# Kernel tuning notes

Hardware: AMD Instinct MI355X
Metric: run time of the kernel (lower is better)

## Reference

```python
import math
import jax, jax.numpy as jnp
from jax import lax
import numpy as np

D_MODEL = 1024
BATCH = 4
SEQ = 4096
DEPTH = 2
DEC_BATCH = 8
DEC_SEQ = 64
PAST_LEN = 1024

CHUNK = 64
DA_HEADS = 4
DA_HEAD_DIM = 64
DA_VDIM = 2 * DA_HEAD_DIM
DA_WIDTH = DA_HEADS * DA_VDIM
ML_HEADS = 4
ML_HEAD_DIM = 64
ML_WIDTH = ML_HEADS * ML_HEAD_DIM
ML_CONV = 4
CM_GROUPS = 4
CM_WIDTH = 256
CM_GROUP_DIM = CM_WIDTH // CM_GROUPS
CM_CHUNK = 128
MIX_WIDTH = DA_WIDTH + ML_WIDTH + CM_WIDTH
SPLIT_SIZES = (DA_WIDTH, DA_WIDTH, DA_WIDTH, ML_WIDTH, ML_WIDTH, ML_WIDTH, ML_HEADS, ML_HEADS, CM_WIDTH, CM_WIDTH)
IN_WIDTH = sum(SPLIT_SIZES)
PEER_HEADS = 8
PEER_KEYS = 128
PEER_EXPERTS = PEER_KEYS * PEER_KEYS
PEER_QDIM = 256
PEER_HALF = PEER_QDIM // 2
PEER_TOPK = 16
PEER_BLOCK = 128
REL_BUCKETS = 32
REL_MAX_DIST = 128
QBLOCK = 128
EPS = 1e-6
NEG_INF = -1e30


def rmsnorm(x, g):
    xf = x.astype(jnp.float32)
    y = xf * lax.rsqrt(jnp.mean(xf * xf, axis=-1, keepdims=True) + EPS)
    return (y * g.astype(jnp.float32)).astype(x.dtype)


def split_proj(p):
    offs = [int(o) for o in np.cumsum(SPLIT_SIZES)[:-1]]
    return jnp.split(p, offs, axis=-1)


def rel_bucket(rel):
    half = REL_BUCKETS // 2
    max_exact = half // 2
    ret = jnp.where(rel > 0, half, 0)
    n = jnp.abs(rel)
    nf = jnp.maximum(n, 1).astype(jnp.float32)
    large = max_exact + (jnp.log(nf / max_exact) / math.log(REL_MAX_DIST / max_exact)
                         * (half - max_exact)).astype(jnp.int32)
    large = jnp.minimum(large, half - 1)
    return ret + jnp.where(n < max_exact, n, large)


def rel_bias(q_pos, k_pos, table):
    b = rel_bucket(k_pos[None, :] - q_pos[:, None])
    return jnp.transpose(table[b], (2, 0, 1)).astype(jnp.float32)


def diff_weights(q, k, bias, mask, lam):
    s = jnp.einsum('bqhcd,bkhcd->bhcqk', q, k).astype(jnp.float32) * (DA_HEAD_DIM ** -0.5)
    s = s + bias[None, :, None]
    if mask is not None:
        s = jnp.where(mask, s, NEG_INF)
    p = jax.nn.softmax(s, axis=-1)
    return p[:, :, 0] - lam * p[:, :, 1]


def diff_attention_prompt(q, k, v, rel_table, lam):
    B, S = q.shape[0], q.shape[1]
    nb = S // QBLOCK
    kk = k.reshape(B, S, DA_HEADS, 2, DA_HEAD_DIM)
    k_pos = jnp.arange(S)
    qb = jnp.moveaxis(q.reshape(B, nb, QBLOCK, DA_HEADS, 2, DA_HEAD_DIM), 1, 0)

    def block(args):
        qi, bi = args
        q_pos = bi * QBLOCK + jnp.arange(QBLOCK)
        mask = (k_pos[None, :] // CHUNK) <= (q_pos[:, None] // CHUNK)
        a = diff_weights(qi, kk, rel_bias(q_pos, k_pos, rel_table), mask, lam)
        return jnp.einsum('bhqk,bkhv->bqhv', a.astype(v.dtype), v)

    o = lax.map(block, (qb, jnp.arange(nb)))
    return jnp.moveaxis(o, 0, 1).reshape(B, S, DA_HEADS, DA_VDIM)


def diff_attention_step(q, k_all, v_all, rel_table, lam, past_len):
    B, L = q.shape[0], q.shape[1]
    K = k_all.shape[1]
    kk = k_all.reshape(B, K, DA_HEADS, 2, DA_HEAD_DIM)
    q_pos = past_len + jnp.arange(L)
    k_pos = jnp.arange(K)
    a = diff_weights(q, kk, rel_bias(q_pos, k_pos, rel_table), None, lam)
    return jnp.einsum('bhqk,bkhv->bqhv', a.astype(v_all.dtype), v_all)


def causal_conv(x, prev, w, b):
    L = x.shape[1]
    xp = jnp.concatenate([prev, x], axis=1)
    y = b
    for i in range(ML_CONV):
        y = y + xp[:, i:i + L] * w[i]
    return y, xp[:, xp.shape[1] - (ML_CONV - 1):]


def mlstm_chunk(state, inp):
    C, n, m = state
    q, k, v, ig, lf = inp
    L = q.shape[2]
    F = jnp.cumsum(lf, axis=-1)
    causal = jnp.tril(jnp.ones((L, L), dtype=bool))
    D = jnp.where(causal, F[..., :, None] - F[..., None, :] + ig[..., None, :], NEG_INF)
    inter = F + m[..., None]
    m_t = jnp.maximum(inter, jnp.max(D, axis=-1))
    Sw = jnp.einsum('bhtd,bhsd->bhts', q, k) * jnp.exp(D - m_t[..., None])
    iw = jnp.exp(inter - m_t)
    num = jnp.einsum('bhts,bhsv->bhtv', Sw, v) + iw[..., None] * jnp.einsum('bhtd,bhdv->bhtv', q, C)
    den = jnp.sum(Sw, axis=-1) + iw * jnp.einsum('bhtd,bhd->bht', q, n)
    h = num / jnp.maximum(jnp.abs(den), jnp.exp(-m_t))[..., None]
    FL = F[..., -1]
    tail = FL[..., None] - F + ig
    m_new = jnp.maximum(FL + m, jnp.max(tail, axis=-1))
    wc = jnp.exp(FL + m - m_new)
    ws = jnp.exp(tail - m_new[..., None])
    C_new = wc[..., None, None] * C + jnp.einsum('bhs,bhsd,bhsv->bhdv', ws, k, v)
    n_new = wc[..., None] * n + jnp.einsum('bhs,bhsd->bhd', ws, k)
    return (C_new, n_new, m_new), h


def peer(x2d, w_q, sub_keys, u_tab, v_tab):
    T = x2d.shape[0]
    Tp = ((T + PEER_BLOCK - 1) // PEER_BLOCK) * PEER_BLOCK
    xb = jnp.pad(x2d, ((0, Tp - T), (0, 0))).reshape(Tp // PEER_BLOCK, PEER_BLOCK, D_MODEL)
    keys = sub_keys.astype(jnp.float32)

    def block(xi):
        q = (xi @ w_q).astype(jnp.float32).reshape(PEER_BLOCK, PEER_HEADS, PEER_QDIM)
        q = q * lax.rsqrt(jnp.mean(q * q, axis=-1, keepdims=True) + EPS)
        q = q.reshape(PEER_BLOCK, PEER_HEADS, 2, PEER_HALF)
        s = jnp.einsum('thcd,hckd->thck', q, keys)
        v1, i1 = lax.top_k(s[:, :, 0], PEER_TOPK)
        v2, i2 = lax.top_k(s[:, :, 1], PEER_TOPK)
        cand = (v1[..., :, None] + v2[..., None, :]).reshape(PEER_BLOCK, PEER_HEADS, PEER_TOPK * PEER_TOPK)
        vs, ci = lax.top_k(cand, PEER_TOPK)
        e = (jnp.take_along_axis(i1, ci // PEER_TOPK, axis=-1) * PEER_KEYS
             + jnp.take_along_axis(i2, ci % PEER_TOPK, axis=-1))
        g = jax.nn.softmax(vs, axis=-1)
        act = jax.nn.gelu(jnp.einsum('thkd,td->thk', u_tab[e], xi).astype(jnp.float32), approximate=False)
        return jnp.einsum('thk,thkd->td', (g * act).astype(v_tab.dtype), v_tab[e])

    y = lax.map(block, xb).reshape(Tp, D_MODEL)
    return y[:T]


def layer(x, past, l, rel_table, norm1_g, w_in, da_lambda, da_subln_g, ml_conv_w, ml_conv_b,
          ml_wq, ml_wk, ml_gate_b, ml_norm_g, ml_skip, cm_norm_g, cm_ws, cm_b, w_out,
          norm2_g, peer_wq, peer_keys, peer_u, peer_v):
    B, L = x.shape[0], x.shape[1]
    f32 = jnp.float32
    lam_init = 0.8 - 0.6 * math.exp(-0.3 * l)
    xn = rmsnorm(x, norm1_g)
    qa, ka, va, mc, mv, mo, mi, mf, cu, cv = split_proj(xn @ w_in)

    q = qa.reshape(B, L, DA_HEADS, 2, DA_HEAD_DIM)
    k_rows = ka.reshape(B, L, DA_HEADS, 2 * DA_HEAD_DIM)
    v_rows = va.reshape(B, L, DA_HEADS, DA_VDIM)
    lp = da_lambda.astype(f32)
    lam = jnp.exp(jnp.sum(lp[0] * lp[1])) - jnp.exp(jnp.sum(lp[2] * lp[3])) + lam_init
    if past is None:
        o_da = diff_attention_prompt(q, k_rows, v_rows, rel_table, lam)
    else:
        past_k, past_v = past[0], past[1]
        k_all = jnp.concatenate([past_k, k_rows], axis=1)
        v_all = jnp.concatenate([past_v, v_rows], axis=1)
        o_da = diff_attention_step(q, k_all, v_all, rel_table, lam, past_k.shape[1])
    o_da = (rmsnorm(o_da, da_subln_g) * (1.0 - lam_init)).reshape(B, L, DA_WIDTH)

    prev = jnp.zeros((B, ML_CONV - 1, ML_WIDTH), x.dtype) if past is None else past[5]
    cc, conv_new = causal_conv(mc, prev, ml_conv_w, ml_conv_b)
    cc = jax.nn.silu(cc)
    cch = cc.reshape(B, L, ML_HEADS, ML_HEAD_DIM)
    qm = jnp.einsum('blhd,hde->bhle', cch, ml_wq).astype(f32)
    km = jnp.einsum('blhd,hde->bhle', cch, ml_wk).astype(f32) * (ML_HEAD_DIM ** -0.5)
    vm = jnp.transpose(mv.reshape(B, L, ML_HEADS, ML_HEAD_DIM), (0, 2, 1, 3)).astype(f32)
    ig = jnp.transpose((mi + ml_gate_b[0]).astype(f32), (0, 2, 1))
    lf = jax.nn.log_sigmoid(jnp.transpose((mf + ml_gate_b[1]).astype(f32), (0, 2, 1)))
    if past is None:
        nc = L // CHUNK
        state0 = (jnp.zeros((B, ML_HEADS, ML_HEAD_DIM, ML_HEAD_DIM), f32),
                  jnp.zeros((B, ML_HEADS, ML_HEAD_DIM), f32),
                  jnp.zeros((B, ML_HEADS), f32))

        def to_chunks(t):
            return jnp.moveaxis(t.reshape(t.shape[:2] + (nc, CHUNK) + t.shape[3:]), 2, 0)

        (C_new, n_new, m_new), hs = lax.scan(
            mlstm_chunk, state0,
            (to_chunks(qm), to_chunks(km), to_chunks(vm), to_chunks(ig), to_chunks(lf)))
        h = jnp.moveaxis(hs, 0, 2).reshape(B, ML_HEADS, L, ML_HEAD_DIM)
    else:
        (C_new, n_new, m_new), h = mlstm_chunk(
            (past[2].astype(f32), past[3].astype(f32), past[4].astype(f32)), (qm, km, vm, ig, lf))
    h = jnp.transpose(h, (0, 2, 1, 3))
    hn = rmsnorm(h, ml_norm_g.reshape(ML_HEADS, ML_HEAD_DIM)).reshape(B, L, ML_WIDTH).astype(x.dtype)
    o_ml = (hn + ml_skip * cc) * jax.nn.sigmoid(mo)

    u = jax.nn.gelu(cu, approximate=False)
    vcm = rmsnorm(jax.nn.gelu(cv, approximate=False), cm_norm_g)
    ws = cm_ws * jnp.tril(jnp.ones((CM_CHUNK, CM_CHUNK), cm_ws.dtype))
    vg = vcm.reshape(B, L, CM_GROUPS, CM_GROUP_DIM)
    if past is None:
        nchunk = L // CM_CHUNK
        vgc = vg.reshape(B, nchunk, CM_CHUNK, CM_GROUPS, CM_GROUP_DIM)
        mixed = jnp.einsum('gts,bnsgd->bntgd', ws, vgc) + cm_b.T[None, None, :, :, None]
        mixed = mixed.reshape(B, L, CM_WIDTH)
    else:
        mixed = jnp.einsum('gts,bsgd->btgd', ws[:, :L, :L], vg) + cm_b[:, :L].T[None, :, :, None]
        mixed = mixed.reshape(B, L, CM_WIDTH)
    o_cm = u * mixed

    x = x + jnp.concatenate([o_da, o_ml, o_cm], axis=-1) @ w_out
# ... rest of the reference not shown
```

## Files before the change

kernel.hip:

```cpp
#include <hip/hip_runtime.h>
#include <hip/hip_cooperative_groups.h>
#include <cstdio>
#include <cstdint>

namespace cg = cooperative_groups;

typedef unsigned short bf16_t;
typedef __attribute__((ext_vector_type(8))) __bf16 bf16x8;
typedef __attribute__((ext_vector_type(2))) __bf16 bf16x2;
typedef __attribute__((ext_vector_type(16))) float f32x16;
typedef __attribute__((ext_vector_type(2))) float f32x2;

#define D_MODEL 1024
#define NTOK 16896
#define NPROMPT 16384
#define SEQ 4096
#define NIN 2816
#define EPS 1e-6f
#define LOG2E 1.4426950408889634f
#define SKEYS 1088
#define NCU_UNITS 1056

constexpr size_t O_Y_P = 0;
constexpr size_t O_Y_S = O_Y_P + 16777216;
// ... 45 lines not shown
constexpr size_t WS_us = al256(WS_vb8 + ((size_t)2*16384*1024));
constexpr size_t WS_vs = al256(WS_us + ((size_t)2*16384*4));
constexpr size_t WS_Kbs = al256(WS_vs + ((size_t)2*16384*4));
constexpr size_t WS_Vts = al256(WS_Kbs + ((size_t)2*8*SKEYS*512*2));
constexpr size_t WS_x = al256(WS_Vts + ((size_t)2*8*4*128*SKEYS*2));
constexpr size_t WS_xn = al256(WS_x + ((size_t)NTOK*1024*4));
constexpr size_t WS_R0 = al256(WS_xn + ((size_t)NTOK*1024*2));
constexpr size_t WS_R0x = WS_R0;
constexpr size_t WS_Qb = al256(WS_R0x + (0));
constexpr size_t WS_Kb = al256(WS_Qb + ((size_t)NTOK*512*2));
constexpr size_t WS_Vt = al256(WS_Kb + ((size_t)NPROMPT*512*2));
constexpr size_t WS_P5 = al256(WS_Vt + ((size_t)16*128*SEQ*2));
constexpr size_t WS_ig = al256(WS_P5 + ((size_t)NTOK*1280*4));
constexpr size_t WS_lf = al256(WS_ig + ((size_t)NTOK*4*4));
constexpr size_t WS_Fc = al256(WS_lf + ((size_t)NTOK*4*4));
constexpr size_t WS_cc = al256(WS_Fc + ((size_t)NTOK*4*4));
constexpr size_t WS_qm = al256(WS_cc + ((size_t)NTOK*256*4));
constexpr size_t WS_km = al256(WS_qm + ((size_t)NTOK*256*4));
constexpr size_t WS_mst = al256(WS_km + ((size_t)NTOK*256*4));
constexpr size_t WS_mnx = al256(WS_mst + (NCU_UNITS*4));
constexpr size_t WS_wcs = al256(WS_mnx + (NCU_UNITS*4));
constexpr size_t WS_FLs = al256(WS_wcs + (NCU_UNITS*4));
constexpr size_t WS_mxt = al256(WS_FLs + (NCU_UNITS*4));
constexpr size_t WS_U = al256(WS_mxt + (NCU_UNITS*4));
constexpr size_t WS_un = al256(WS_U + ((size_t)NCU_UNITS*4096*4));
constexpr size_t WS_Cst = al256(WS_un + ((size_t)NCU_UNITS*64*4));
constexpr size_t WS_nst = al256(WS_Cst + ((size_t)NCU_UNITS*4096*4));
constexpr size_t WS_END_MIXER = al256(WS_nst + ((size_t)NCU_UNITS*64*4));
constexpr size_t WS_qp = al256(WS_R0x + (0));
constexpr size_t WS_sc = al256(WS_qp + ((size_t)NTOK*2048*2));
constexpr size_t WS_eidx = al256(WS_sc + ((size_t)NTOK*2048*4));
constexpr size_t WS_egate = al256(WS_eidx + ((size_t)NTOK*128*4));
constexpr size_t WS_esu = al256(WS_egate + ((size_t)NTOK*128*4));
constexpr size_t WS_END_PEER = al256(WS_esu + ((size_t)NTOK*128*4));
constexpr size_t WS_NEED = WS_END_MIXER > WS_END_PEER ? WS_END_MIXER : WS_END_PEER;

struct Params {
  const float* in[30];
  float* out;
  char* ws;
  __device__ __forceinline__ const float* x_prompt() const { return in[0]; }
  __device__ __forceinline__ const float* x_sample() const { return in[1]; }
  __device__ __forceinline__ const float* cache_k() const { return in[2]; }
  __device__ __forceinline__ const float* cache_v() const { return in[3]; }
  __device__ __forceinline__ const float* w_in() const { return in[9]; }
  __device__ __forceinline__ const float* da_lambda() const { return in[10]; }
  __device__ __forceinline__ const float* rel_table() const { return in[12]; }
  __device__ __forceinline__ const float* w_out() const { return in[23]; }
  __device__ __forceinline__ const float* peer_wq() const { return in[25]; }
  __device__ __forceinline__ const float* peer_keys() const { return in[26]; }
  __device__ __forceinline__ const float* peer_u() const { return in[27]; }
  __device__ __forceinline__ const float* peer_v() const { return in[28]; }
  __device__ __forceinline__ const float* st_c() const { return reinterpret_cast<const float*>(ws + WS_sp) + SP_st_c; }
  __device__ __forceinline__ const float* st_n() const { return reinterpret_cast<const float*>(ws + WS_sp) + SP_st_n; }
  __device__ __forceinline__ const float* st_m() const { return reinterpret_cast<const float*>(ws + WS_sp) + SP_st_m; }
  __device__ __forceinline__ const float* st_conv() const { return reinterpret_cast<const float*>(ws + WS_sp) + SP_st_conv; }
  __device__ __forceinline__ const float* norm1_g() const { return reinterpret_cast<const float*>(ws + WS_sp) + SP_norm1_g; }
  __device__ __forceinline__ const float* da_subln_g() const { return reinterpret_cast<const float*>(ws + WS_sp) + SP_da_subln_g; }
  __device__ __forceinline__ const float* ml_conv_w() const { return reinterpret_cast<const float*>(ws + WS_sp) + SP_ml_conv_w; }
  __device__ __forceinline__ const float* ml_conv_b() const { return reinterpret_cast<const float*>(ws + WS_sp) + SP_ml_conv_b; }
  __device__ __forceinline__ const float* ml_wq() const { return reinterpret_cast<const float*>(ws + WS_sp) + SP_ml_wq; }
  __device__ __forceinline__ const float* ml_wk() const { return reinterpret_cast<const float*>(ws + WS_sp) + SP_ml_wk; }
  __device__ __forceinline__ const float* ml_gate_b() const { return reinterpret_cast<const float*>(ws + WS_sp) + SP_ml_gate_b; }
  __device__ __forceinline__ const float* ml_norm_g() const { return reinterpret_cast<const float*>(ws + WS_sp) + SP_ml_norm_g; }
  __device__ __forceinline__ const float* ml_skip() const { return reinterpret_cast<const float*>(ws + WS_sp) + SP_ml_skip; }
  __device__ __forceinline__ const float* cm_norm_g() const { return reinterpret_cast<const float*>(ws + WS_sp) + SP_cm_norm_g; }
  __device__ __forceinline__ const float* cm_ws() const { return reinterpret_cast<const float*>(ws + WS_sp) + SP_cm_ws; }
// ... 10 lines not shown
  __device__ __forceinline__ bf16_t* keysb() const { return reinterpret_cast<bf16_t*>(ws + WS_keysb); }
  __device__ __forceinline__ unsigned char* ub8() const { return reinterpret_cast<unsigned char*>(ws + WS_ub8); }
  __device__ __forceinline__ unsigned char* vb8() const { return reinterpret_cast<unsigned char*>(ws + WS_vb8); }
  __device__ __forceinline__ float* us() const { return reinterpret_cast<float*>(ws + WS_us); }
  __device__ __forceinline__ float* vs() const { return reinterpret_cast<float*>(ws + WS_vs); }
  __device__ __forceinline__ bf16_t* Kbs() const { return reinterpret_cast<bf16_t*>(ws + WS_Kbs); }
  __device__ __forceinline__ bf16_t* Vts() const { return reinterpret_cast<bf16_t*>(ws + WS_Vts); }
  __device__ __forceinline__ float* x() const { return reinterpret_cast<float*>(ws + WS_x); }
  __device__ __forceinline__ bf16_t* xn() const { return reinterpret_cast<bf16_t*>(ws + WS_xn); }
  __device__ __forceinline__ bf16_t* Qb() const { return reinterpret_cast<bf16_t*>(ws + WS_Qb); }
  __device__ __forceinline__ bf16_t* Kb() const { return reinterpret_cast<bf16_t*>(ws + WS_Kb); }
  __device__ __forceinline__ bf16_t* Vt() const { return reinterpret_cast<bf16_t*>(ws + WS_Vt); }
  __device__ __forceinline__ float* P5() const { return reinterpret_cast<float*>(ws + WS_P5); }
  __device__ __forceinline__ float* ig() const { return reinterpret_cast<float*>(ws + WS_ig); }
  __device__ __forceinline__ float* lf() const { return reinterpret_cast<float*>(ws + WS_lf); }
  __device__ __forceinline__ float* Fc() const { return reinterpret_cast<float*>(ws + WS_Fc); }
  __device__ __forceinline__ float* cc() const { return reinterpret_cast<float*>(ws + WS_cc); }
  __device__ __forceinline__ float* qm() const { return reinterpret_cast<float*>(ws + WS_qm); }
  __device__ __forceinline__ float* km() const { return reinterpret_cast<float*>(ws + WS_km); }
  __device__ __forceinline__ float* mst() const { return reinterpret_cast<float*>(ws + WS_mst); }
  __device__ __forceinline__ float* mnx() const { return reinterpret_cast<float*>(ws + WS_mnx); }
  __device__ __forceinline__ float* wcs() const { return reinterpret_cast<float*>(ws + WS_wcs); }
  __device__ __forceinline__ float* FLs() const { return reinterpret_cast<float*>(ws + WS_FLs); }
  __device__ __forceinline__ float* mxt() const { return reinterpret_cast<float*>(ws + WS_mxt); }
  __device__ __forceinline__ float* U() const { return reinterpret_cast<float*>(ws + WS_U); }
  __device__ __forceinline__ float* un() const { return reinterpret_cast<float*>(ws + WS_un); }
  __device__ __forceinline__ float* Cst() const { return reinterpret_cast<float*>(ws + WS_Cst); }
  __device__ __forceinline__ float* nst() const { return reinterpret_cast<float*>(ws + WS_nst); }
  __device__ __forceinline__ bf16_t* qp() const { return reinterpret_cast<bf16_t*>(ws + WS_qp); }
  __device__ __forceinline__ float* sc() const { return reinterpret_cast<float*>(ws + WS_sc); }
  __device__ __forceinline__ int* eidx() const { return reinterpret_cast<int*>(ws + WS_eidx); }
  __device__ __forceinline__ float* egate() const { return reinterpret_cast<float*>(ws + WS_egate); }
  __device__ __forceinline__ float* esu() const { return reinterpret_cast<float*>(ws + WS_esu); }
};

__device__ __forceinline__ unsigned pack2(float a, float b) {
  f32x2 v = {a, b};
  bf16x2 r = __builtin_convertvector(v, bf16x2);
  return *reinterpret_cast<unsigned*>(&r);
}
__device__ __forceinline__ bf16_t f2bf(float a) { return (bf16_t)(pack2(a, 0.f) & 0xFFFFu); }
__device__ __forceinline__ float bf_lo(unsigned u) { return __uint_as_float(u << 16); }
__device__ __forceinline__ float bf_hi(unsigned u) { return __uint_as_float(u & 0xFFFF0000u); }
__device__ __forceinline__ float gelu_exact(float x) { return 0.5f * x * (1.f + erff(x * 0.70710678118654752f)); }
__device__ __forceinline__ float sigmoidf_(float x) { return 1.f / (1.f + __expf(-x)); }
template <int CTRL>
__device__ __forceinline__ float dpp_f(float v) {
  return __builtin_bit_cast(float, __builtin_amdgcn_update_dpp(0, __builtin_bit_cast(int, v), CTRL, 0xf, 0xf, true));
}
__device__ __forceinline__ float swap16_sum(float x) {
  auto s = __builtin_amdgcn_permlane16_swap(__float_as_uint(x), __float_as_uint(x), false, false);
  return __uint_as_float(s[0]) + __uint_as_float(s[1]);
}
__device__ __forceinline__ float swap32_sum(float x) {
  auto s = __builtin_amdgcn_permlane32_swap(__float_as_uint(x), __float_as_uint(x), false, false);
  return __uint_as_float(s[0]) + __uint_as_float(s[1]);
}
__device__ __forceinline__ float swap16_max(float x) {
  auto s = __builtin_amdgcn_permlane16_swap(__float_as_uint(x), __float_as_uint(x), false, false);
  return fmaxf(__uint_as_float(s[0]), __uint_as_float(s[1]));
}
__device__ __forceinline__ float swap32_max(float x) {
  auto s = __builtin_amdgcn_permlane32_swap(__float_as_uint(x), __float_as_uint(x), false, false);
  return fmaxf(__uint_as_float(s[0]), __uint_as_float(s[1]));
}
__device__ __forceinline__ float row16_sum(float v) {
// ... 301 lines not shown
    __builtin_amdgcn_global_load_lds((const unsigned*)(Ath + (size_t)(8 * j) * lda + (KT) * 64 + cch * 8),           \
                                     (LAS unsigned*)(sA + (BUF) * 16384 + (w * 4 + j) * 1024 + lane * 16), 16, 0, 0); \
    __builtin_amdgcn_global_load_lds((const unsigned*)(Bth + (size_t)(8 * j) * ldb + (KT) * 64 + cch * 8),           \
                                     (LAS unsigned*)(sB + (BUF) * 16384 + (w * 4 + j) * 1024 + lane * 16), 16, 0, 0); \
  }
    GEMM_STAGE(0, 0)
    __syncthreads();
    for (int kt = 0; kt < NK; ++kt) {
      const int buf = kt & 1;
      if (kt + 1 < NK) { GEMM_STAGE(kt + 1, buf ^ 1) }
      const char* cA = sA + buf * 16384;
      const char* cB = sB + buf * 16384;
#pragma unroll
      for (int ks = 0; ks < 4; ++ks) {
        bf16x8 af[2], bfr[2];
#pragma unroll
        for (int i = 0; i < 2; ++i) {
          int row = wm * 64 + i * 32 + lr; int pc = (ks * 2 + lh) ^ ((row >> 1) & 7);
          af[i] = as_bf16x8(*reinterpret_cast<const uint4*>(cA + row * 128 + pc * 16));
        }
#pragma unroll
        for (int j = 0; j < 2; ++j) {
          int row = wn * 64 + j * 32 + lr; int pc = (ks * 2 + lh) ^ ((row >> 1) & 7);
          bfr[j] = as_bf16x8(*reinterpret_cast<const uint4*>(cB + row * 128 + pc * 16));
        }
#pragma unroll
        for (int i = 0; i < 2; ++i)
#pragma unroll
          for (int j = 0; j < 2; ++j)
            acc[i][j] = __builtin_amdgcn_mfma_f32_32x32x16_bf16(af[i], bfr[j], acc[i][j], 0, 0, 0);
      }
      __syncthreads();
    }
    if (EPI != EPI_WIN) {
#pragma unroll
      for (int i = 0; i < 2; ++i)
#pragma unroll
        for (int j = 0; j < 2; ++j)
#pragma unroll
          for (int r = 0; r < 16; ++r) {
            int t = mt * 128 + wm * 64 + i * 32 + (r & 3) + 8 * (r >> 2) + 4 * lh;
            int n = nt * 128 + wn * 64 + j * 32 + lr;
            gemm_store<EPI>(p, l, t, n, acc[i][j][r]);
          }
    } else {
      const int seg = nt >> 2;
#pragma unroll
      for (int i = 0; i < 2; ++i)
#pragma unroll
        for (int j = 0; j < 2; ++j) {
          const int n = nt * 128 + wn * 64 + j * 32 + lr;
          if (nt < 4) {
#pragma unroll
            for (int r = 0; r < 16; ++r) {
              int t = mt * 128 + wm * 64 + i * 32 + (r & 3) + 8 * (r >> 2) + 4 * lh;
              p.Qb()[(size_t)t * 512 + n] = f2bf(acc[i][j][r] * (0.125f * LOG2E));
            }
          } else if (nt < 8) {
            const int n2 = n - 512;
#pragma unroll
            for (int r = 0; r < 16; ++r) {
              int t = mt * 128 + wm * 64 + i * 32 + (r & 3) + 8 * (r >> 2) + 4 * lh;
              float v = acc[i][j][r];
              if (t < NPROMPT) {
                p.out[O_K_P + (size_t)l * (4 * 4096 * 512) + (size_t)t * 512 + n2] = v;
                p.Kb()[(size_t)t * 512 + n2] = f2bf(v);
              } else {
// ... 561 lines not shown
      const int c = s0 >> 5;
      if (rtA < nrt && c <= rtA) mfma32_f32<32>(accA, s_ws + rtA * 32 * 33, 33, 1, s_vg + s0 * 64 + ct * 32, 64, 1, lane);
      if (rtB < nrt && c <= rtB) mfma32_f32<32>(accB, s_ws + rtB * 32 * 33, 33, 1, s_vg + s0 * 64 + ct * 32, 64, 1, lane);
    }
    __syncthreads();
#pragma unroll
    for (int r = 0; r < 16; ++r) {
      const int tr = (r & 3) + 8 * (r >> 2) + 4 * (lane >> 5);
      if (rtA < nrt) s_vg[(rtA * 32 + tr) * 64 + ct * 32 + (lane & 31)] = accA[r];
      if (rtB < nrt) s_vg[(rtB * 32 + tr) * 64 + ct * 32 + (lane & 31)] = accB[r];
    }
    __syncthreads();
    {
      const int ty = tid >> 4, tx = tid & 15;
      if (ty * 8 < L) {
#pragma unroll
        for (int i = 0; i < 8; ++i) {
          const int t = ty * 8 + i;
          const float bb = p.cm_b()[(l * 4 + g) * 128 + t];
          const size_t tg = (size_t)(token0 + t);
          float4 a4 = *reinterpret_cast<const float4*>(s_vg + t * 64 + tx * 4);
          float4 u4 = *reinterpret_cast<const float4*>(p.P5() + tg * 1280 + 768 + g * 64 + tx * 4);
          *reinterpret_cast<uint2*>(p.xn() + tg * 1024 + 768 + g * 64 + tx * 4) =
              make_uint2(pack2(u4.x * (a4.x + bb), u4.y * (a4.y + bb)), pack2(u4.z * (a4.z + bb), u4.w * (a4.w + bb)));
        }
      }
    }
  }
}

__device__ __forceinline__ int mono_key(float v) { int b = __float_as_int(v); return b ^ ((b >> 31) & 0x7FFFFFFF); }
__device__ __forceinline__ float mono_val(int k) { int b = k ^ ((k >> 31) & 0x7FFFFFFF); return __int_as_float(b); }

#define INS16(L, kv)                                   \
  {                                                    \
    int _v = (kv);                                     \
    _Pragma("unroll") for (int _j = 0; _j < 16; ++_j) { \
      int _t = max(L[_j], _v);                         \
      _v = min(L[_j], _v);                             \
      L[_j] = _t;                                      \
    }                                                  \
  }

__device__ __forceinline__ void ph_topk(const Params& p, int l, char* smem, int bid, int nblk) {
  const int tid = tid_opaque(), lane = tid & 63, w = tid >> 6;
  float* s_tile = reinterpret_cast<float*>(smem) + w * (64 * 33);
  int* s_list = reinterpret_cast<int*>(smem + 4 * 64 * 33 * 4) + w * (2 * 16 * 64);
  float* s_ss = reinterpret_cast<float*>(smem + 4 * 64 * 33 * 4 + 4 * 2 * 16 * 64 * 4) + w * 64;
  for (int u = bid * 4 + w; u < 264 * 8; u += nblk * 4) {
    const int tg = u >> 3, h = u & 7;
    const int t0 = tg * 64;
#pragma unroll 2
    for (int i = 0; i < 32; ++i) {
      const int tt = 2 * i + (lane >> 5);
      uint4 qv = *reinterpret_cast<const uint4*>(p.qp() + (size_t)(t0 + tt) * 2048 + h * 256 + (lane & 31) * 8);
      float a0 = bf_lo(qv.x), a1 = bf_hi(qv.x), a2 = bf_lo(qv.y), a3 = bf_hi(qv.y);
      float a4 = bf_lo(qv.z), a5 = bf_hi(qv.z), a6 = bf_lo(qv.w), a7 = bf_hi(qv.w);
      float ss = a0 * a0 + a1 * a1 + a2 * a2 + a3 * a3 + a4 * a4 + a5 * a5 + a6 * a6 + a7 * a7;
      ss = swap16_sum(row16_sum(ss));
      if ((lane & 31) == 0) s_ss[tt] = ss;
    }
    int L1[16], L2[16];
#pragma unroll
    for (int j = 0; j < 16; ++j) { L1[j] = (int)0x80000000; L2[j] = (int)0x80000000; }
#pragma unroll
    for (int c = 0; c < 2; ++c) {
#pragma unroll 1
      for (int ps = 0; ps < 4; ++ps) {
        const float* src = p.sc() + (size_t)t0 * 2048 + h * 256 + c * 128 + ps * 32;
#pragma unroll
        for (int j = 0; j < 8; ++j) {
          int tt = (lane >> 3) + 8 * j, f4 = lane & 7;
          float4 v = *reinterpret_cast<const float4*>(src + (size_t)tt * 2048 + f4 * 4);
          float* d = s_tile + tt * 33 + f4 * 4;
          d[0] = v.x; d[1] = v.y; d[2] = v.z; d[3] = v.w;
        }
#pragma unroll 4
        for (int s = 0; s < 32; ++s) {
          float v = s_tile[lane * 33 + s];
          int key = (mono_key(v) & ~127) | (127 - (ps * 32 + s));
          if (c == 0) INS16(L1, key) else INS16(L2, key)
        }
      }
    }
#pragma unroll
    for (int j = 0; j < 16; ++j) { s_list[(0 * 16 + j) * 64 + lane] = 127 - (L1[j] & 127); s_list[(1 * 16 + j) * 64 + lane] = 127 - (L2[j] & 127); }
    float v1[16], v2[16];
#pragma unroll
    for (int j = 0; j < 16; ++j) { v1[j] = mono_val(L1[j] & ~127); v2[j] = mono_val(L2[j] & ~127); }
    int LC[16];
#pragma unroll
    for (int j = 0; j < 16; ++j) LC[j] = (int)0x80000000;
#pragma unroll
// ... 152 lines not shown
  y2[0] += w2 * __builtin_amdgcn_cvt_pk_f32_fp8(v.x, false);
  y2[1] += w2 * __builtin_amdgcn_cvt_pk_f32_fp8(v.x, true);
  y2[2] += w2 * __builtin_amdgcn_cvt_pk_f32_fp8(v.y, false);
  y2[3] += w2 * __builtin_amdgcn_cvt_pk_f32_fp8(v.y, true);
  y2[4] += w2 * __builtin_amdgcn_cvt_pk_f32_fp8(v.z, false);
  y2[5] += w2 * __builtin_amdgcn_cvt_pk_f32_fp8(v.z, true);
  y2[6] += w2 * __builtin_amdgcn_cvt_pk_f32_fp8(v.w, false);
  y2[7] += w2 * __builtin_amdgcn_cvt_pk_f32_fp8(v.w, true);
}

struct GU { uint4 ur[4]; f32x4 su; };
struct GV { uint4 vr[4]; f32x4 gt; };
#define GREC 384
__device__ __forceinline__ void gload_u(GU& U, const float* rec, int i4, const unsigned char* u8, unsigned loff) {
  const f32x4 ev = *reinterpret_cast<const f32x4*>(rec + i4);
  U.su = *reinterpret_cast<const f32x4*>(rec + 256 + i4);
  const int e0 = __builtin_amdgcn_readfirstlane(__float_as_int(ev.x)), e1 = __builtin_amdgcn_readfirstlane(__float_as_int(ev.y));
  const int e2 = __builtin_amdgcn_readfirstlane(__float_as_int(ev.z)), e3 = __builtin_amdgcn_readfirstlane(__float_as_int(ev.w));
  U.ur[0] = *reinterpret_cast<const uint4*>(u8 + (size_t)e0 * 1024 + loff);
  U.ur[1] = *reinterpret_cast<const uint4*>(u8 + (size_t)e1 * 1024 + loff);
  U.ur[2] = *reinterpret_cast<const uint4*>(u8 + (size_t)e2 * 1024 + loff);
  U.ur[3] = *reinterpret_cast<const uint4*>(u8 + (size_t)e3 * 1024 + loff);
}
__device__ __forceinline__ void gload_v(GV& V, const float* rec, int i4, const unsigned char* v8, unsigned loff) {
  const f32x4 ev = *reinterpret_cast<const f32x4*>(rec + i4);
  V.gt = *reinterpret_cast<const f32x4*>(rec + 128 + i4);
  const int e0 = __builtin_amdgcn_readfirstlane(__float_as_int(ev.x)), e1 = __builtin_amdgcn_readfirstlane(__float_as_int(ev.y));
  const int e2 = __builtin_amdgcn_readfirstlane(__float_as_int(ev.z)), e3 = __builtin_amdgcn_readfirstlane(__float_as_int(ev.w));
  V.vr[0] = *reinterpret_cast<const uint4*>(v8 + (size_t)e0 * 1024 + loff);
  V.vr[1] = *reinterpret_cast<const uint4*>(v8 + (size_t)e1 * 1024 + loff);
  V.vr[2] = *reinterpret_cast<const uint4*>(v8 + (size_t)e2 * 1024 + loff);
  V.vr[3] = *reinterpret_cast<const uint4*>(v8 + (size_t)e3 * 1024 + loff);
}
__device__ __forceinline__ void gstep(GU& U, GV& V, const uint4* xl, f32x2* y2, const float* nrec, int ni4,
                                      const unsigned char* u8, const unsigned char* v8, unsigned loff, int lane) {
  f32x2 x2[8];
  {
    const uint4 xa = xl[0], xb = xl[1];
    x2[0] = f32x2{bf_lo(xa.x), bf_hi(xa.x)}; x2[1] = f32x2{bf_lo(xa.y), bf_hi(xa.y)};
    x2[2] = f32x2{bf_lo(xa.z), bf_hi(xa.z)}; x2[3] = f32x2{bf_lo(xa.w), bf_hi(xa.w)};
    x2[4] = f32x2{bf_lo(xb.x), bf_hi(xb.x)}; x2[5] = f32x2{bf_lo(xb.y), bf_hi(xb.y)};
    x2[6] = f32x2{bf_lo(xb.z), bf_hi(xb.z)}; x2[7] = f32x2{bf_lo(xb.w), bf_hi(xb.w)};
  }
  float d[4], su[4];
#pragma unroll
  for (int q = 0; q < 4; ++q) { d[q] = dot16_fp8v(x2, U.ur[q]); su[q] = U.su[q]; }
  gload_u(U, nrec, ni4, u8, loff);
#pragma unroll
  for (int q = 0; q < 4; ++q) d[q] = wave_sum(d[q]) * su[q];
  float dv = d[0]; dv = (lane == 1) ? d[1] : dv; dv = (lane == 2) ? d[2] : dv; dv = (lane == 3) ? d[3] : dv;
  const float av = gelu_exact(dv);
#pragma unroll
  for (int q = 0; q < 4; ++q) {
    const float act = __int_as_float(__builtin_amdgcn_readlane(__float_as_int(av), q));
    axpy16_fp8v(y2, V.gt[q] * act, V.vr[q]);
  }
  gload_v(V, nrec, ni4, v8, loff);
}
__device__ __forceinline__ void gsort_token(const Params& p, int t, float* rec, int lane) {
  const int e0 = p.eidx()[(size_t)t * 128 + lane], e1 = p.eidx()[(size_t)t * 128 + 64 + lane];
  const float g0 = p.egate()[(size_t)t * 128 + lane], g1 = p.egate()[(size_t)t * 128 + 64 + lane];
  const float q0 = p.esu()[(size_t)t * 128 + lane], q1 = p.esu()[(size_t)t * 128 + 64 + lane];
  int base = 0;
#pragma unroll 4
  for (int s = 0; s < 16; ++s) {
    const unsigned long long m0 = __ballot((e0 >> 10) == s), m1 = __ballot((e1 >> 10) == s);
    const int c0 = __popcll(m0), c1 = __popcll(m1);
    const int p0 = base + (int)__builtin_amdgcn_mbcnt_hi((unsigned)(m0 >> 32), __builtin_amdgcn_mbcnt_lo((unsigned)m0, 0));
    const int p1 = base + c0 + (int)__builtin_amdgcn_mbcnt_hi((unsigned)(m1 >> 32), __builtin_amdgcn_mbcnt_lo((unsigned)m1, 0));
    if ((e0 >> 10) == s) { rec[p0] = __int_as_float(e0); rec[128 + p0] = g0; rec[256 + p0] = q0; }
    if ((e1 >> 10) == s) { rec[p1] = __int_as_float(e1); rec[128 + p1] = g1; rec[256 + p1] = q1; }
    base += c0 + c1;
  }
}
__device__ __forceinline__ void gload_x(const Params& p, int t, uint4* xl, int lane) {
  xl[0] = *reinterpret_cast<const uint4*>(p.xn() + (size_t)t * 1024 + lane * 16);
  xl[1] = *reinterpret_cast<const uint4*>(p.xn() + (size_t)t * 1024 + lane * 16 + 8);
}
template <bool LAST>
__device__ __forceinline__ void gstore_x(const Params& p, int l, int t, const f32x2* y2, int lane) {
  float* xr = p.x() + (size_t)t * 1024 + lane * 16;
  float4 a[4];
  float ss = 0.f;
#pragma unroll
  for (int j = 0; j < 4; ++j) {
    a[j] = reinterpret_cast<float4*>(xr)[j];
    a[j].x += y2[2 * j].x; a[j].y += y2[2 * j].y; a[j].z += y2[2 * j + 1].x; a[j].w += y2[2 * j + 1].y;
    ss += a[j].x * a[j].x + a[j].y * a[j].y + a[j].z * a[j].z + a[j].w * a[j].w;
  }
  ss = wave_sum(ss);
  const float r = rsqrtf(ss * (1.f / 1024.f) + EPS);
// ... 32 lines not shown
      float ai = pre[0]; ai = lane == 1 ? pre[1] : ai; ai = lane == 2 ? pre[2] : ai; ai = lane == 3 ? pre[3] : ai;
      float f = pre[4]; f = lane == 1 ? pre[5] : f; f = lane == 2 ? pre[6] : f; f = lane == 3 ? pre[7] : f;
      p.ig()[(size_t)t * 4 + lane] = ai + p.ml_gate_b()[(l + 1) * 8 + lane];
      const float z = f + p.ml_gate_b()[(l + 1) * 8 + 4 + lane];
      p.lf()[(size_t)t * 4 + lane] = fminf(z, 0.f) - log1pf(expf(-fabsf(z)));
    }
  }
}

template <bool LAST>
__device__ __forceinline__ void ph_gather2(const Params& p, int l, char* smem, int bid, int nblk) {
  const int tid = tid_opaque(), lane = tid & 63, w = tid >> 6;
  const unsigned char* u8 = p.ub8() + (size_t)l * 16384 * 1024;
  const unsigned char* v8 = p.vb8() + (size_t)l * 16384 * 1024;
  const unsigned loff = (unsigned)lane * 16u;
  float* rec = reinterpret_cast<float*>(smem) + w * (GT * GREC);
  uint4* xl = reinterpret_cast<uint4*>(smem + 4 * GT * GREC * 4) + (w * GT * 64 + lane) * 2;
  const int rot = (bid & 7) * 4;
  const int nwaves = nblk * 4, wg = bid * 4 + w;
  const int nfull = (NTOK / (nwaves * GT)) * nwaves;
  for (int grp = wg; grp < nfull; grp += nwaves) {
    const int t0 = grp * GT;
    int lane_s = lane; asm volatile("" : "+v"(lane_s));
#pragma unroll 1
    for (int ti = 0; ti < GT; ++ti) {
      gload_x(p, t0 + ti, xl + ti * 128, lane_s);
      gsort_token(p, t0 + ti, rec + ti * GREC, lane_s);
    }
    f32x2 y2[GT][8];
#pragma unroll
    for (int ti = 0; ti < GT; ++ti)
#pragma unroll
      for (int i = 0; i < 8; ++i) y2[ti][i] = f32x2{0.f, 0.f};
    GU U; GV V;
    gload_u(U, rec, (rot & 31) * 4, u8, loff);
    gload_v(V, rec, (rot & 31) * 4, v8, loff);
#pragma unroll 1
    for (int b = 0; b < 32; ++b) {
      const int bo = ((b + rot) & 31) * 4, bn = ((b + 1 + rot) & 31) * 4;
      gstep(U, V, xl + 0 * 128, y2[0], rec + 1 * GREC, bo, u8, v8, loff, lane);
      __builtin_amdgcn_sched_barrier(0);
      gstep(U, V, xl + 1 * 128, y2[1], rec + 2 * GREC, bo, u8, v8, loff, lane);
      __builtin_amdgcn_sched_barrier(0);
      gstep(U, V, xl + 2 * 128, y2[2], rec + 3 * GREC, bo, u8, v8, loff, lane);
      __builtin_amdgcn_sched_barrier(0);
      gstep(U, V, xl + 3 * 128, y2[3], rec, bn, u8, v8, loff, lane);
    }
    int lane_e = lane; asm volatile("" : "+v"(lane_e));
#pragma unroll
    for (int ti = 0; ti < GT; ++ti) gstore_x<LAST>(p, l, t0 + ti, y2[ti], lane_e);
  }
  float* ysum = reinterpret_cast<float*>(smem + 4 * GT * GREC * 4 + 4 * GT * 2048);
  for (int t = nfull * GT + bid; t < NTOK; t += nblk) {
    f32x2 y2[8];
    gload_x(p, t, xl, lane);
#pragma unroll
    for (int i = 0; i < 8; ++i) y2[i] = f32x2{0.f, 0.f};
    gsort_token(p, t, rec, lane);
    GU U; GV V;
    gload_u(U, rec, (w * 8) * 4, u8, loff);
    gload_v(V, rec, (w * 8) * 4, v8, loff);
#pragma unroll 1
    for (int b = 0; b < 8; ++b) gstep(U, V, xl, y2, rec, (w * 8 + ((b + 1) & 7)) * 4, u8, v8, loff, lane);
    __syncthreads();
#pragma unroll
    for (int i = 0; i < 8; ++i) { ysum[w * 1024 + lane * 16 + 2 * i] = y2[i].x; ysum[w * 1024 + lane * 16 + 2 * i + 1] = y2[i].y; }
    __syncthreads();
    if (w == 0) {
#pragma unroll
      for (int i = 0; i < 8; ++i) {
        y2[i].x += ysum[1024 + lane * 16 + 2 * i] + ysum[2048 + lane * 16 + 2 * i] + ysum[3072 + lane * 16 + 2 * i];
        y2[i].y += ysum[1024 + lane * 16 + 2 * i + 1] + ysum[2048 + lane * 16 + 2 * i + 1] + ysum[3072 + lane * 16 + 2 * i + 1];
      }
      gstore_x<LAST>(p, l, t, y2, lane);
    }
  }
}

#define XB_TMO      128
// ... 93 lines not shown
#if PROBE == 7 || PROBE == 20
  GSYNC();
  ph_cmlp(PP(false), L, smem, BN);
#endif
  GSYNC();
  ph_mlU(PP(false), L, smem, BN);
#if PROBE == 9 || PROBE == 20
  GSYNC();
  ph_mlU(PP(false), L, smem, BN);
#endif
  GSYNC();
  ph_mlscan(PP(false), L, BN);
#if PROBE == 10 || PROBE == 20
  GSYNC();
  ph_mlscan(PP(false), L, BN);
#endif
  GSYNC();
  ph_mlout(PP(false), L, smem, BN);
#if PROBE == 6 || PROBE == 20
  GSYNC();
  ph_mlout(PP(false), L, smem, BN);
#endif
  GSYNC();
  ph_gemm<EPI_WOUT>(PP(false), L, smem, BN);
  GSYNC();
  ph_rmsnorm<1>(PP(false), L, BN);
  GSYNC();
  ph_gemm<EPI_PQ>(PP(false), L, smem, BN);
#if PROBE == 2
  GSYNC();
  ph_gemm<EPI_PQ>(PP(false), L, smem, BN);
#endif
  GSYNC();
  ph_gemm<EPI_SC>(PP(false), L, smem, BN);
#if PROBE == 3
  GSYNC();
  ph_gemm<EPI_SC>(PP(false), L, smem, BN);
#endif
  GSYNC();
  ph_topk(PP(false), L, smem, BN);
#if PROBE == 5
  GSYNC();
  ph_topk(PP(false), L, smem, BN);
#endif
  GSYNC();
  ph_gather2<(L == 1)>(PP(false), L, smem, BN);
  GSYNC();
}

__global__ void __launch_bounds__(256, 2) mega_kernel(Params p) {
  __shared__ __attribute__((aligned(16))) char smem[SMEM_BYTES];
  __shared__ uint4 xb_words;
  cg::grid_group grid = cg::this_grid();
  const int bid = blockIdx.x, nblk = gridDim.x;
  if (threadIdx.x == 0) xb_words = make_uint4(0u, 0u, 0u, 0u);
  __syncthreads();
  XcdBarrier xb = xcd_barrier_post(reinterpret_cast<unsigned*>(p.ws), (volatile LAS unsigned*)&xb_words);
  grid.sync();
  ph_prep(PP(true), smem, BN);
#if PROBE == 12
  GSYNC();
  ph_prep(PP(true), smem, BN);
#endif
  GSYNC();
  layer_phases<0>(p, smem, xb, bid, nblk);
  layer_phases<1>(p, smem, xb, bid, nblk);
}

static inline size_t align_up(size_t v, size_t a) { return (v + a - 1) / a * a; }

extern "C" void kernel_launch(void* const* d_in, const int* in_sizes, int n_in, void* d_out, int out_size, void* d_ws,
                              size_t ws_size, hipStream_t stream) {
// ... 21 lines not shown
```

Measured before the change: 3.149 ms.

## Fuse PEER score GEMM into query epilogue, interleave gather steps, faster GELU/top-k

The PEER query GEMM epilogue now stages each bf16 query tile in LDS and multiplies it right away by the matching 128-key block, writing scores directly. This removes the separate score GEMM phase, its grid sync and the query reload. The same epilogue writes per-tile partial sums of squares so top-k no longer recomputes query norms. Top-k insertion now uses a med3-style network, and the gather loop processes two tokens per step with paired cross-lane reductions. It also swaps exact erf GELU for an Abramowitz-Stegun approximation, which adds small numerical error.

```diff
diff --git a/kernel.hip b/kernel.hip
--- a/kernel.hip
+++ b/kernel.hip
@@ -101,7 +101,8 @@
 constexpr size_t WS_eidx = al256(WS_sc + ((size_t)NTOK*2048*4));
 constexpr size_t WS_egate = al256(WS_eidx + ((size_t)NTOK*128*4));
 constexpr size_t WS_esu = al256(WS_egate + ((size_t)NTOK*128*4));
-constexpr size_t WS_END_PEER = al256(WS_esu + ((size_t)NTOK*128*4));
+constexpr size_t WS_ssp = al256(WS_esu + ((size_t)NTOK*128*4));
+constexpr size_t WS_END_PEER = al256(WS_ssp + ((size_t)NTOK*32*4));
 constexpr size_t WS_NEED = WS_END_MIXER > WS_END_PEER ? WS_END_MIXER : WS_END_PEER;
 
 struct Params {
@@ -178,6 +179,7 @@
   __device__ __forceinline__ int* eidx() const { return reinterpret_cast<int*>(ws + WS_eidx); }
   __device__ __forceinline__ float* egate() const { return reinterpret_cast<float*>(ws + WS_egate); }
   __device__ __forceinline__ float* esu() const { return reinterpret_cast<float*>(ws + WS_esu); }
+  __device__ __forceinline__ float* ssp() const { return reinterpret_cast<float*>(ws + WS_ssp); }
 };
 
 __device__ __forceinline__ unsigned pack2(float a, float b) {
@@ -545,7 +547,83 @@
       }
       __syncthreads();
     }
-    if (EPI != EPI_WIN) {
+    if (EPI == EPI_PQ) {
+      int lane_q = lane; asm volatile("" : "+v"(lane_q));
+      const int lr = lane_q & 31, lh = lane_q >> 5;
+      char* sA2 = smem;
+      char* sB2 = smem + 32768;
+      const bf16_t* kg = p.keysb() + ((size_t)l * 16 + nt) * 128 * 128;
+#pragma unroll
+      for (int jj = 0; jj < 8; ++jj) {
+        const int I = w * 8 + jj;
+        const int row = I * 4 + (lane_q >> 4);
+        const int cch = (lane_q & 15) ^ (row & 15);
+        __builtin_amdgcn_global_load_lds((const unsigned*)(kg + (size_t)row * 128 + cch * 8),
+                                         (LAS unsigned*)(sB2 + I * 1024 + lane_q * 16), 16, 0, 0);
+      }
+#pragma unroll
+      for (int i = 0; i < 2; ++i) {
+        float rs[16];
+#pragma unroll
+        for (int r = 0; r < 16; ++r) rs[r] = 0.f;
+#pragma unroll
+        for (int j = 0; j < 2; ++j) {
+          const int n = wn * 64 + j * 32 + lr;
+#pragma unroll
+          for (int r = 0; r < 16; ++r) {
+            const int row = wm * 64 + i * 32 + (r & 3) + 8 * (r >> 2) + 4 * lh;
+            const float v = acc[i][j][r];
+            rs[r] += v * v;
+            *reinterpret_cast<bf16_t*>(sA2 + row * 256 + (((n >> 3) ^ (row & 15)) * 16) + (n & 7) * 2) = f2bf(v);
+          }
+        }
+#pragma unroll
+        for (int r = 0; r < 16; ++r) {
+          const float s = swap16_sum(row16_sum(rs[r]));
+          if (lr == 0) {
+            const int t = mt * 128 + wm * 64 + i * 32 + (r & 3) + 8 * (r >> 2) + 4 * lh;
+            p.ssp()[(size_t)t * 32 + nt * 2 + wn] = s;
+          }
+        }
+      }
+      __syncthreads();
+      f32x16 sc2[2][2];
+#pragma unroll
+      for (int i = 0; i < 2; ++i)
+#pragma unroll
+        for (int j = 0; j < 2; ++j)
+#pragma unroll
+          for (int r = 0; r < 16; ++r) sc2[i][j][r] = 0.f;
+#pragma unroll
+      for (int ks = 0; ks < 8; ++ks) {
+        bf16x8 af[2], bfr[2];
+#pragma unroll
+        for (int i = 0; i < 2; ++i) {
+          const int row = wm * 64 + i * 32 + lr;
+          af[i] = as_bf16x8(*reinterpret_cast<const uint4*>(sA2 + row * 256 + (((ks * 2 + lh) ^ (row & 15)) * 16)));
+        }
+#pragma unroll
+        for (int j = 0; j < 2; ++j) {
+          const int row = wn * 64 + j * 32 + lr;
+          bfr[j] = as_bf16x8(*reinterpret_cast<const uint4*>(sB2 + row * 256 + (((ks * 2 + lh) ^ (row & 15)) * 16)));
+        }
+#pragma unroll
+        for (int i = 0; i < 2; ++i)
+#pragma unroll
+          for (int j = 0; j < 2; ++j)
+            sc2[i][j] = __builtin_amdgcn_mfma_f32_32x32x16_bf16(af[i], bfr[j], sc2[i][j], 0, 0, 0);
+      }
+#pragma unroll
+      for (int i = 0; i < 2; ++i)
+#pragma unroll
+        for (int j = 0; j < 2; ++j)
+#pragma unroll
+          for (int r = 0; r < 16; ++r) {
+            const int t = mt * 128 + wm * 64 + i * 32 + (r & 3) + 8 * (r >> 2) + 4 * lh;
+            p.sc()[(size_t)t * 2048 + nt * 128 + wn * 64 + j * 32 + lr] = sc2[i][j][r];
+          }
+      __syncthreads();
+    } else if (EPI != EPI_WIN) {
 #pragma unroll
       for (int i = 0; i < 2; ++i)
 #pragma unroll
@@ -1173,14 +1251,12 @@
 __device__ __forceinline__ int mono_key(float v) { int b = __float_as_int(v); return b ^ ((b >> 31) & 0x7FFFFFFF); }
 __device__ __forceinline__ float mono_val(int k) { int b = k ^ ((k >> 31) & 0x7FFFFFFF); return __int_as_float(b); }
 
-#define INS16(L, kv)                                   \
-  {                                                    \
-    int _v = (kv);                                     \
-    _Pragma("unroll") for (int _j = 0; _j < 16; ++_j) { \
-      int _t = max(L[_j], _v);                         \
-      _v = min(L[_j], _v);                             \
-      L[_j] = _t;                                      \
-    }                                                  \
+__device__ __forceinline__ int med3i(int a, int b, int c) { return max(min(a, b), min(max(a, b), c)); }
+#define INS16(L, kv)                                                          \
+  {                                                                           \
+    const int _v = (kv);                                                      \
+    _Pragma("unroll") for (int _j = 15; _j >= 1; --_j) L[_j] = med3i(L[_j - 1], L[_j], _v); \
+    L[0] = max(L[0], _v);                                                     \
   }
 
 __device__ __forceinline__ void ph_topk(const Params& p, int l, char* smem, int bid, int nblk) {
@@ -1191,15 +1267,9 @@
   for (int u = bid * 4 + w; u < 264 * 8; u += nblk * 4) {
     const int tg = u >> 3, h = u & 7;
     const int t0 = tg * 64;
-#pragma unroll 2
-    for (int i = 0; i < 32; ++i) {
-      const int tt = 2 * i + (lane >> 5);
-      uint4 qv = *reinterpret_cast<const uint4*>(p.qp() + (size_t)(t0 + tt) * 2048 + h * 256 + (lane & 31) * 8);
-      float a0 = bf_lo(qv.x), a1 = bf_hi(qv.x), a2 = bf_lo(qv.y), a3 = bf_hi(qv.y);
-      float a4 = bf_lo(qv.z), a5 = bf_hi(qv.z), a6 = bf_lo(qv.w), a7 = bf_hi(qv.w);
-      float ss = a0 * a0 + a1 * a1 + a2 * a2 + a3 * a3 + a4 * a4 + a5 * a5 + a6 * a6 + a7 * a7;
-      ss = swap16_sum(row16_sum(ss));
-      if ((lane & 31) == 0) s_ss[tt] = ss;
+    {
+      const float4 pp = *reinterpret_cast<const float4*>(p.ssp() + (size_t)(t0 + lane) * 32 + h * 4);
+      s_ss[lane] = pp.x + pp.y + pp.z + pp.w;
     }
     int L1[16], L2[16];
 #pragma unroll
@@ -1418,6 +1488,80 @@
   V.vr[2] = *reinterpret_cast<const uint4*>(v8 + (size_t)e2 * 1024 + loff);
   V.vr[3] = *reinterpret_cast<const uint4*>(v8 + (size_t)e3 * 1024 + loff);
 }
+__device__ __forceinline__ float gelu_as(float z) {
+  const float x = fabsf(z) * 0.70710678118654752f;
+  const float t = __builtin_amdgcn_rcpf(fmaf(0.3275911f, x, 1.f));
+  float pl = fmaf(1.061405429f, t, -1.453152027f);
+  pl = fmaf(pl, t, 1.421413741f); pl = fmaf(pl, t, -0.284496736f); pl = fmaf(pl, t, 0.254829592f);
+  const float e = __builtin_amdgcn_exp2f(-x * x * LOG2E);
+  const float erfa = 1.f - pl * t * e;
+  return 0.5f * z + 0.5f * fabsf(z) * erfa;
+}
+template <int PAT>
+__device__ __forceinline__ float swz_f(float v) { return __int_as_float(__builtin_amdgcn_ds_swizzle(__float_as_int(v), PAT)); }
+
+__device__ __forceinline__ void gstep2(GU& UA, GV& VA, GU& UB, GV& VB, const uint4* xlA, const uint4* xlB, f32x2* yA, f32x2* yB,
+                                       const float* recA, const float* recB, int ci4, const float* nxtA, const float* nxtB, int ni4,
+                                       const unsigned char* u8, const unsigned char* v8, unsigned loff, int lane) {
+  float d[8];
+  {
+    f32x2 x2[8];
+    const uint4 xa = xlA[0], xb = xlA[1];
+    x2[0] = f32x2{bf_lo(xa.x), bf_hi(xa.x)}; x2[1] = f32x2{bf_lo(xa.y), bf_hi(xa.y)};
+    x2[2] = f32x2{bf_lo(xa.z), bf_hi(xa.z)}; x2[3] = f32x2{bf_lo(xa.w), bf_hi(xa.w)};
+    x2[4] = f32x2{bf_lo(xb.x), bf_hi(xb.x)}; x2[5] = f32x2{bf_lo(xb.y), bf_hi(xb.y)};
+    x2[6] = f32x2{bf_lo(xb.z), bf_hi(xb.z)}; x2[7] = f32x2{bf_lo(xb.w), bf_hi(xb.w)};
+#pragma unroll
+    for (int q = 0; q < 4; ++q) d[q] = dot16_fp8v(x2, UA.ur[q]);
+  }
+  gload_u(UA, nxtA, ni4, u8, loff);
+  {
+    f32x2 x2[8];
+    const uint4 xa = xlB[0], xb = xlB[1];
+    x2[0] = f32x2{bf_lo(xa.x), bf_hi(xa.x)}; x2[1] = f32x2{bf_lo(xa.y), bf_hi(xa.y)};
+    x2[2] = f32x2{bf_lo(xa.z), bf_hi(xa.z)}; x2[3] = f32x2{bf_lo(xa.w), bf_hi(xa.w)};
+    x2[4] = f32x2{bf_lo(xb.x), bf_hi(xb.x)}; x2[5] = f32x2{bf_lo(xb.y), bf_hi(xb.y)};
+    x2[6] = f32x2{bf_lo(xb.z), bf_hi(xb.z)}; x2[7] = f32x2{bf_lo(xb.w), bf_hi(xb.w)};
+#pragma unroll
+    for (int q = 0; q < 4; ++q) d[4 + q] = dot16_fp8v(x2, UB.ur[q]);
+  }
+  gload_u(UB, nxtB, ni4, u8, loff);
+  const bool b0 = lane & 1, b1 = lane & 2, b2 = lane & 4;
+  float a[4];
+#pragma unroll
+  for (int j = 0; j < 4; ++j) {
+    const float keep = b0 ? d[4 + j] : d[j], send = b0 ? d[j] : d[4 + j];
+    a[j] = keep + dpp_f<0xB1>(send);
+  }
+  float c2[2];
+#pragma unroll
+  for (int j = 0; j < 2; ++j) {
+    const float keep = b1 ? a[2 + j] : a[j], send = b1 ? a[j] : a[2 + j];
+    c2[j] = keep + dpp_f<0x4E>(send);
+  }
+  float tot;
+  {
+    const float keep = b2 ? c2[1] : c2[0], send = b2 ? c2[0] : c2[1];
+    tot = keep + swz_f<0x101F>(send);
+  }
+  tot += swz_f<0x201F>(tot);
+  tot = swap32_sum(swap16_sum(tot));
+  const int pq = ((lane >> 1) & 1) * 2 + ((lane >> 2) & 1);
+  const float* rl = (b0 ? recB : recA) + ci4 + pq;
+  const float z = tot * rl[256];
+  const float wv = rl[128] * gelu_as(z);
+#pragma unroll
+  for (int q = 0; q < 4; ++q) {
+    const int ln = ((q >> 1) & 1) * 2 + (q & 1) * 4;
+    const float wa = __int_as_float(__builtin_amdgcn_readlane(__float_as_int(wv), ln));
+    const float wb = __int_as_float(__builtin_amdgcn_readlane(__float_as_int(wv), ln + 1));
+    axpy16_fp8v(yA, wa, VA.vr[q]);
+    axpy16_fp8v(yB, wb, VB.vr[q]);
+  }
+  gload_v(VA, nxtA, ni4, v8, loff);
+  gload_v(VB, nxtB, ni4, v8, loff);
+}
+
 __device__ __forceinline__ void gstep(GU& U, GV& V, const uint4* xl, f32x2* y2, const float* nrec, int ni4,
                                       const unsigned char* u8, const unsigned char* v8, unsigned loff, int lane) {
   f32x2 x2[8];
@@ -1435,7 +1579,7 @@
 #pragma unroll
   for (int q = 0; q < 4; ++q) d[q] = wave_sum(d[q]) * su[q];
   float dv = d[0]; dv = (lane == 1) ? d[1] : dv; dv = (lane == 2) ? d[2] : dv; dv = (lane == 3) ? d[3] : dv;
-  const float av = gelu_exact(dv);
+  const float av = gelu_as(dv);
 #pragma unroll
   for (int q = 0; q < 4; ++q) {
     const float act = __int_as_float(__builtin_amdgcn_readlane(__float_as_int(av), q));
@@ -1443,6 +1587,7 @@
   }
   gload_v(V, nrec, ni4, v8, loff);
 }
+
 __device__ __forceinline__ void gsort_token(const Params& p, int t, float* rec, int lane) {
   const int e0 = p.eidx()[(size_t)t * 128 + lane], e1 = p.eidx()[(size_t)t * 128 + 64 + lane];
   const float g0 = p.egate()[(size_t)t * 128 + lane], g1 = p.egate()[(size_t)t * 128 + 64 + lane];
@@ -1541,19 +1686,16 @@
     for (int ti = 0; ti < GT; ++ti)
 #pragma unroll
       for (int i = 0; i < 8; ++i) y2[ti][i] = f32x2{0.f, 0.f};
-    GU U; GV V;
-    gload_u(U, rec, (rot & 31) * 4, u8, loff);
-    gload_v(V, rec, (rot & 31) * 4, v8, loff);
+    GU U0, U1; GV V0, V1;
+    gload_u(U0, rec, (rot & 31) * 4, u8, loff); gload_v(V0, rec, (rot & 31) * 4, v8, loff);
+    gload_u(U1, rec + GREC, (rot & 31) * 4, u8, loff); gload_v(V1, rec + GREC, (rot & 31) * 4, v8, loff);
 #pragma unroll 1
     for (int b = 0; b < 32; ++b) {
       const int bo = ((b + rot) & 31) * 4, bn = ((b + 1 + rot) & 31) * 4;
-      gstep(U, V, xl + 0 * 128, y2[0], rec + 1 * GREC, bo, u8, v8, loff, lane);
+      gstep2(U0, V0, U1, V1, xl, xl + 128, y2[0], y2[1], rec, rec + GREC, bo, rec + 2 * GREC, rec + 3 * GREC, bo, u8, v8, loff, lane);
       __builtin_amdgcn_sched_barrier(0);
-      gstep(U, V, xl + 1 * 128, y2[1], rec + 2 * GREC, bo, u8, v8, loff, lane);
+      gstep2(U0, V0, U1, V1, xl + 256, xl + 384, y2[2], y2[3], rec + 2 * GREC, rec + 3 * GREC, bo, rec, rec + GREC, bn, u8, v8, loff, lane);
       __builtin_amdgcn_sched_barrier(0);
-      gstep(U, V, xl + 2 * 128, y2[2], rec + 3 * GREC, bo, u8, v8, loff, lane);
-      __builtin_amdgcn_sched_barrier(0);
-      gstep(U, V, xl + 3 * 128, y2[3], rec, bn, u8, v8, loff, lane);
     }
     int lane_e = lane; asm volatile("" : "+v"(lane_e));
 #pragma unroll
@@ -1713,12 +1855,6 @@
   ph_gemm<EPI_PQ>(PP(false), L, smem, BN);
 #endif
   GSYNC();
-  ph_gemm<EPI_SC>(PP(false), L, smem, BN);
-#if PROBE == 3
-  GSYNC();
-  ph_gemm<EPI_SC>(PP(false), L, smem, BN);
-#endif
-  GSYNC();
   ph_topk(PP(false), L, smem, BN);
 #if PROBE == 5
   GSYNC();
```

Result: faster. 3.000 ms (-4.7%).
